# Kernel tuning notes

Hardware: AMD Instinct MI355X
Metric: run time of the kernel (lower is better)

Reference implementation:

```python
import math
import jax
import jax.numpy as jnp
from jax import lax

D_MODEL = 1024
BATCH = 16
SEQ = 2048
DEPTH = 2
DEC_BATCH = 8
DEC_SEQ = 64
PAST_LEN = 4096

CHUNK = 64
EPS = 1e-6
N_BRANCH = 4
D_BR = 512
D_A = 512
G_A = 4
CH_A = D_A // G_A
MLP_CHUNK = 128
D_B = 512
S5_GROUP = 16
G_B = D_B // S5_GROUP
P_B = 64
H_C = 4
DK_C = 64
DV_C = 128
D_C = H_C * DV_C
GATE_RANK = 16
GATE_TAU = 16.0
H_D = 4
DH_D = 64
D_D = H_D * 2 * DH_D
Q_BLOCK = 128
D_FF = 2816
CONV_W = 3
IN_SPLITS = (D_A, D_A, D_B, H_C * DK_C, H_C * DK_C, D_C, GATE_RANK, D_C,
             H_D * 2 * DH_D, H_D * 2 * DH_D, D_D, N_BRANCH * D_MODEL)
N_IN = sum(IN_SPLITS)


def rms_norm(x, g):
    xf = x.astype(jnp.float32)
    y = xf * lax.rsqrt(jnp.mean(xf * xf, axis=-1, keepdims=True) + EPS)
    return (y * g.astype(jnp.float32)).astype(x.dtype)


def split_in(proj):
    pts, acc = [], 0
    for s in IN_SPLITS[:-1]:
        acc += s
        pts.append(acc)
    return jnp.split(proj, pts, axis=-1)


def gmlp_mix(a_u, a_v, v_g, ws, bs):
    B, T, _ = a_u.shape
    u = jax.nn.gelu(a_u)
    v = rms_norm(jax.nn.gelu(a_v), v_g)
    L = min(MLP_CHUNK, T)
    n = T // L
    causal = jnp.tril(jnp.ones((L, L), dtype=bool))
    w = jnp.where(causal, ws[:, :L, :L], 0)
    vg = v.reshape(B, n, L, G_A, CH_A)
    mixed = jnp.einsum('gts,bnsgc->bntgc', w, vg) + jnp.transpose(bs[:, :L])[None, None, :, :, None]
    return u * mixed.reshape(B, T, D_A), v


def _complex_affine_combine(e1, e2):
    a1r, a1i, b1r, b1i = e1
    a2r, a2i, b2r, b2i = e2
    return (a1r * a2r - a1i * a2i, a1r * a2i + a1i * a2r,
            a2r * b1r - a2i * b1i + b2r, a2r * b1i + a2i * b1r + b2i)


def s5_mix(x, h0_re, h0_im, lam_re, lam_im, log_dt, b_re, b_im, c_re, c_im, d_skip, w_glu, b_glu):
    B, T, _ = x.shape
    f32 = jnp.float32
    xf = x.astype(f32)
    lr, li = lam_re.astype(f32), lam_im.astype(f32)
    dt = jnp.exp(log_dt.astype(f32))[:, None]
    mag = jnp.exp(lr * dt)
    ar, ai = mag * jnp.cos(li * dt), mag * jnp.sin(li * dt)
    den = lr * lr + li * li
    nr, ni = ar - 1.0, ai
    kr, ki = (nr * lr + ni * li) / den, (ni * lr - nr * li) / den
    br_, bi_ = b_re.astype(f32), b_im.astype(f32)
    bbar_re = kr[..., None] * br_ - ki[..., None] * bi_
    bbar_im = kr[..., None] * bi_ + ki[..., None] * br_
    xg = xf.reshape(B, T, G_B, S5_GROUP)
    bu_re = jnp.einsum('gpc,btgc->tbgp', bbar_re, xg)
    bu_im = jnp.einsum('gpc,btgc->tbgp', bbar_im, xg)
    a_re = jnp.broadcast_to(ar[None, None], (T, 1, G_B, P_B))
    a_im = jnp.broadcast_to(ai[None, None], (T, 1, G_B, P_B))
    ca_re, ca_im, s_re, s_im = lax.associative_scan(_complex_affine_combine, (a_re, a_im, bu_re, bu_im), axis=0)
    h0r, h0i = h0_re.astype(f32)[None], h0_im.astype(f32)[None]
    h_re = s_re + ca_re * h0r - ca_im * h0i
    h_im = s_im + ca_re * h0i + ca_im * h0r
    y = (jnp.einsum('gcp,tbgp->btgc', c_re.astype(f32), h_re)
         - jnp.einsum('gcp,tbgp->btgc', c_im.astype(f32), h_im))
    y = y.reshape(B, T, D_B) + d_skip.astype(f32) * xf
    z = jax.nn.gelu(y)
    out = z * jax.nn.sigmoid(z @ w_glu.astype(f32) + b_glu.astype(f32))
    return out.astype(x.dtype), h_re[-1], h_im[-1]


def gla_mix(q, k, v, log_a, S0):
    B, T = q.shape[:2]
    L = min(CHUNK, T)
    n = T // L

    def to_chunks(t):
        return t.reshape(B, n, L, H_C, t.shape[-1]).transpose(1, 0, 3, 2, 4)

    causal = jnp.tril(jnp.ones((L, L), dtype=bool))

    def step(S, inp):
        qc, kc, vc, gc = inp
        b = jnp.cumsum(gc, axis=2)
        qe = qc * jnp.exp(b)
        ke = kc * jnp.exp(-b)
        att = jnp.where(causal, jnp.einsum('bhid,bhjd->bhij', qe, ke), 0.0)
        o = jnp.einsum('bhij,bhjv->bhiv', att, vc) + jnp.einsum('bhid,bhdv->bhiv', qe, S)
        bl = b[:, :, -1:, :]
        S_new = (jnp.exp(bl[:, :, 0, :])[..., None] * S
                 + jnp.einsum('bhjd,bhjv->bhdv', kc * jnp.exp(bl - b), vc))
        return S_new, o

    S_fin, o = lax.scan(step, S0, (to_chunks(q), to_chunks(k), to_chunks(v), to_chunks(log_a)))
    return o.transpose(1, 0, 3, 2, 4).reshape(B, T, H_C, DV_C), S_fin


def diff_core(q, k, v, lam, mask):
    s = jnp.einsum('bqhcd,bkhcd->bhcqk', q, k) * (DH_D ** -0.5)
    if mask is not None:
        s = jnp.where(mask, s, -jnp.inf)
    p = jax.nn.softmax(s, axis=-1)
    att = p[:, :, 0] - lam * p[:, :, 1]
    return jnp.einsum('bhqk,bkhv->bqhv', att, v)


def diff_attn_prompt(q, k, v, lam):
    B, T = q.shape[:2]
    nb = T // Q_BLOCK
    qb = q.reshape(B, nb, Q_BLOCK, H_D, 2, DH_D).transpose(1, 0, 2, 3, 4, 5)
    kchunk = jnp.arange(T) // CHUNK

    def one(args):
        qblk, i = args
        qchunk = (i * Q_BLOCK + jnp.arange(Q_BLOCK)) // CHUNK
        mask = kchunk[None, :] <= qchunk[:, None]
        return diff_core(qblk, k, v, lam, mask)

    o = lax.map(one, (qb, jnp.arange(nb)))
    return o.transpose(1, 0, 2, 3, 4).reshape(B, T, H_D, 2 * DH_D)


def conv_ffn(x, prev, w_up, conv_w, conv_b, w_down):
    T = x.shape[1]
    up = x @ w_up
    hp = jnp.concatenate([prev.astype(up.dtype), up], axis=1)
    c = conv_b + sum(conv_w[j] * hp[:, j:j + T] for j in range(CONV_W))
    gate, val = jnp.split(c, 2, axis=-1)
    return (jax.nn.silu(gate) * val) @ w_down, hp[:, T:]


def trunk_layer(x, pl, layer_idx, st, prompt):
    B, T, _ = x.shape
    f32 = jnp.float32
    h = rms_norm(x, pl['norm1_g'])
    (a_u, a_v, s5_in, c_q, c_k, c_v, c_code, c_r,
     d_q, d_k, d_v, gate_logits) = split_in(h @ pl['w_in'])
    ya, v_rows = gmlp_mix(a_u, a_v, pl['gmlp_v_g'], pl['gmlp_ws'], pl['gmlp_bs'])
    yb, ssm_re, ssm_im = s5_mix(s5_in, st['ssm_re'], st['ssm_im'], pl['s5_lam_re'], pl['s5_lam_im'],
                                pl['s5_log_dt'], pl['s5_b_re'], pl['s5_b_im'], pl['s5_c_re'], pl['s5_c_im'],
                                pl['s5_d'], pl['s5_w_glu'], pl['s5_b_glu'])
    qg = c_q.astype(f32).reshape(B, T, H_C, DK_C) * (DK_C ** -0.5)
    kg = c_k.astype(f32).reshape(B, T, H_C, DK_C)
    vg = c_v.astype(f32).reshape(B, T, H_C, DV_C)
    log_a = jax.nn.log_sigmoid((c_code @ pl['gla_w_alpha'] + pl['gla_b_alpha']).astype(f32)) / GATE_TAU
    og, gla_S = gla_mix(qg, kg, vg, log_a.reshape(B, T, H_C, DK_C), st['gla'].astype(f32))
    yc = (rms_norm(og, pl['gla_norm_g']) * jax.nn.silu(c_r.astype(f32).reshape(B, T, H_C, DV_C)))
    yc = yc.reshape(B, T, D_C).astype(x.dtype)
    lam_init = 0.8 - 0.6 * math.exp(-0.3 * layer_idx)
    dl = pl['diff_lambda'].astype(f32)
    lam = jnp.exp(jnp.sum(dl[0] * dl[1])) - jnp.exp(jnp.sum(dl[2] * dl[3])) + lam_init
    dq = rms_norm(d_q.astype(f32).reshape(B, T, H_D, 2, DH_D), pl['diff_qnorm_g'])
    dk = rms_norm(d_k.astype(f32).reshape(B, T, H_D, 2, DH_D), pl['diff_knorm_g'])
    dv = d_v.astype(f32).reshape(B, T, H_D, 2 * DH_D)
    if prompt:
        od = diff_attn_prompt(dq, dk, dv, lam)
    else:
        k_all = jnp.concatenate([st['k'].astype(f32), dk], axis=1)
        v_all = jnp.concatenate([st['v'].astype(f32), dv], axis=1)
        od = diff_core(dq, k_all, v_all, lam, None)
    yd = (rms_norm(od, pl['diff_subln_g']) * (1.0 - lam_init)).reshape(B, T, D_D).astype(x.dtype)
    gl = (gate_logits + pl['b_gate']).reshape(B, T, N_BRANCH, D_MODEL)
    ys = (ya, yb, yc, yd)
    merged = sum(jax.nn.sigmoid(gl[:, :, b]) * (ys[b] @ pl['w_branch'][b]) for b in range(N_BRANCH))
    x = x + merged @ pl['w_out']
    f, conv_rows = conv_ffn(rms_norm(x, pl['norm2_g']), st['ffn_conv'], pl['ffn_w_up'],
                            pl['ffn_conv_w'], pl['ffn_conv_b'], pl['ffn_w_down'])
    x = x + f
    new = dict(diff_k=dk.astype(x.dtype), diff_v=dv.astype(x.dtype), ssm_re=ssm_re.astype(x.dtype),
               ssm_im=ssm_im.astype(x.dtype), gla=gla_S.astype(x.dtype), ffn_conv=conv_rows,
               gmlp_v=v_rows)
    return x, new


def setup_inputs(seed: int = 0) -> dict:
    key = jax.random.key(seed)
    ks = iter(jax.random.split(key, 64))
    f32 = jnp.float32

    def nrm(shape, scale=1.0):
        return scale * jax.random.normal(next(ks), shape, f32)

    def gain(shape):
        return 1.0 + nrm(shape, 0.02)

    return {
        'x_prompt': nrm((BATCH, SEQ, D_MODEL)),
        'x_sample': nrm((DEC_BATCH, DEC_SEQ, D_MODEL)),
        'cache_diff_k': nrm((DEPTH, DEC_BATCH, PAST_LEN, H_D, 2, DH_D)),
        'cache_diff_v': nrm((DEPTH, DEC_BATCH, PAST_LEN, H_D, 2 * DH_D)),
        'state_ssm_re': nrm((DEPTH, DEC_BATCH, G_B, P_B), 0.1),
        'state_ssm_im': nrm((DEPTH, DEC_BATCH, G_B, P_B), 0.1),
        'state_gla': nrm((DEPTH, DEC_BATCH, H_C, DK_C, DV_C), 0.3),
        'state_ffn_conv': nrm((DEPTH, DEC_BATCH, CONV_W - 1, 2 * D_FF)),
        'norm1_g': gain((DEPTH, D_MODEL)),
        'w_in': nrm((DEPTH, D_MODEL, N_IN), D_MODEL ** -0.5),
        'b_gate': nrm((DEPTH, N_BRANCH * D_MODEL), 0.1),
        'gmlp_v_g': gain((DEPTH, D_A)),
        'gmlp_ws': nrm((DEPTH, G_A, MLP_CHUNK, MLP_CHUNK), 0.5 * MLP_CHUNK ** -0.5),
        'gmlp_bs': 1.0 + nrm((DEPTH, G_A, MLP_CHUNK), 0.1),
        's5_lam_re': -0.5 + nrm((DEPTH, G_B, P_B), 0.01),
        's5_lam_im': jnp.pi * jnp.arange(P_B, dtype=f32) + nrm((DEPTH, G_B, P_B), 0.01),
        's5_log_dt': jax.random.uniform(next(ks), (DEPTH, G_B), f32, math.log(1e-3), math.log(1e-1)),
        's5_b_re': nrm((DEPTH, G_B, P_B, S5_GROUP), (2 * S5_GROUP) ** -0.5),
        's5_b_im': nrm((DEPTH, G_B, P_B, S5_GROUP), (2 * S5_GROUP) ** -0.5),
        's5_c_re': nrm((DEPTH, G_B, S5_GROUP, P_B), P_B ** -0.5),
        's5_c_im': nrm((DEPTH, G_B, S5_GROUP, P_B), P_B ** -0.5),
        's5_d': nrm((DEPTH, D_B)),
# ... rest of the reference not shown
```

## Files before the change

kernel.hip:

```cpp
#include <hip/hip_runtime.h>
#include <hip/hip_cooperative_groups.h>
#include <cstdio>
namespace cg = cooperative_groups;

#define LAS __attribute__((address_space(3)))
#define DEV __device__ __forceinline__
typedef unsigned short u16;
typedef short bf16x8 __attribute__((ext_vector_type(8)));
typedef float f32x4 __attribute__((ext_vector_type(4)));
typedef float f32x2 __attribute__((ext_vector_type(2)));
typedef unsigned u32x4 __attribute__((ext_vector_type(4)));
typedef unsigned u32x2 __attribute__((ext_vector_type(2)));

constexpr int MTP = 32768, MT = 33280;
constexpr int NINP = 8960;
constexpr int NMIX = 19;
constexpr int GATE0 = 4864;
constexpr float EPS = 1e-6f;
constexpr float LOG2E = 1.4426950408889634f;

constexpr size_t O_Y = 0, O_DKP = 34078720, O_DVP = 67633152, O_SREP = 101187584, O_SIMP = 101253120, O_GLAP = 101318656,
                 O_FCP = 102367232, O_DKS = 102727680, O_DVS = 103251968, O_SRES = 103776256, O_SIMS = 103809024, O_GLAS = 103841792,
                 O_FCS = 104366080, O_GMV = 104546304;

// ... 11 lines not shown
constexpr size_t W_DKP = W_CODE + (size_t)MT * 16 * 4;
constexpr size_t W_DKS = W_DKP + (size_t)MTP * 512 * 2;
constexpr size_t W_DVTP = W_DKS + (size_t)8 * 4160 * 512 * 2;
constexpr size_t W_DVTS = W_DVTP + (size_t)MTP * 512 * 2;
constexpr size_t W_ROWSQ = W_DVTS + (size_t)8 * 4160 * 512 * 2;
constexpr size_t W_MISC = W_ROWSQ + (size_t)MT * 4;
constexpr size_t W_WIN = W_MISC + 4096;
constexpr size_t W_WBR = W_WIN + (size_t)NINP * 1024 * 2;
constexpr size_t W_WOUT = W_WBR + (size_t)2 * 1024 * 1024 * 2;
constexpr size_t W_WGLU = W_WOUT + (size_t)1024 * 1024 * 2;
constexpr size_t W_WUP = W_WGLU + (size_t)512 * 512 * 2;
constexpr size_t W_WDN = W_WUP + (size_t)5632 * 1024 * 2;
constexpr size_t W_MFS = W_WDN + (size_t)1024 * 2816 * 2;
constexpr size_t W_BAR = W_MFS + (size_t)512 * 1024 * 4;
constexpr size_t W_WM = W_BAR + 16384;
constexpr size_t W_END = W_WM + (size_t)4 * 128 * 128 * 2;
constexpr size_t W_MERGED = W_CQ;
constexpr size_t W_SCR = W_DKP;
constexpr size_t W_ACT = W_P1;
constexpr size_t W_HEAD = W_DVTP;
constexpr size_t W_TAIL = W_HEAD + (size_t)520 * 2 * 5632 * 4;
static_assert(W_TAIL + (size_t)520 * 2 * 5632 * 4 <= W_ROWSQ, "head/tail alias");
static_assert((size_t)MT * 2816 * 2 <= W_CQ - W_P1, "act alias");

struct Params { const float* in[38]; float* out; unsigned char* ws; };
typedef const __attribute__((address_space(4))) Params CP;

DEV int tid_o() { int t = threadIdx.x; asm volatile("" : "+v"(t)); return t; }
DEV int bid_o() { int t = blockIdx.x; asm volatile("" : "+s"(t)); return t; }
DEV float bf2f(u16 v) { return __uint_as_float(((unsigned)v) << 16); }
typedef __bf16 b16x2 __attribute__((ext_vector_type(2)));
// ... 126 lines not shown
#undef PG8_LDB
#undef PG8_MMA
#undef PG8_WAIT_V
#undef PG8_WAIT_L
#undef PG8_BAR
#undef PG8_SCHED
}
}
using pg8::GUnit;
typedef f32x4 AccT[2][2][4][2];

#define FOR_AM _Pragma("unroll") for (int ai = 0; ai < 2; ++ai) _Pragma("unroll") for (int m = 0; m < 4; ++m)
#define FOR_BN _Pragma("unroll") for (int bj = 0; bj < 2; ++bj) _Pragma("unroll") for (int n = 0; n < 2; ++n)

struct EpiIn {
    int l; float* out; unsigned char* ws; const float* qg; const float* kg;
    DEV void operator()(const AccT& acc, const GUnit& u, int wr, int wc, int fr, int fq) const {
        const int pn = u.pn; const bool smp = u.pm >= 128;
        const int rowb = u.pm * 256 + wr * 64 + fr;
        const int ct0 = wc * 32 + 4 * fq;
        u16* P1 = (u16*)(ws + W_P1); u16* P2 = (u16*)(ws + W_P2);
        if (pn < 2) {
            FOR_AM { const int row = rowb + ai * 128 + m * 16; FOR_BN { f32x4 v = acc[ai][bj][m][n];
                for (int e = 0; e < 4; ++e) v[e] = fgelu(v[e]);
                *(u32x2*)(P1 + (size_t)row * 1024 + pn * 256 + ct0 + bj * 128 + n * 16) = pk4(v); } }
        } else if (pn < 4 || pn == 8 || pn == 9 || pn == 16 || pn == 17) {
            const int kind = pn < 4 ? 0 : (pn < 10 ? 1 : 2);
            const int cseg = (pn & 1) * 256;
            u16* dstT; int T, toff = 0;
            if (kind == 0) { dstT = (u16*)(ws + W_GVT) + (smp ? (size_t)16 * 512 * 2048 : 0); T = smp ? 64 : 2048; }
            else if (kind == 1) { dstT = (u16*)(ws + W_CVT) + (smp ? (size_t)16 * 512 * 2048 : 0); T = smp ? 64 : 2048; }
            else { dstT = (u16*)(ws + (smp ? W_DVTS : W_DVTP)); T = smp ? 4160 : 2048; toff = smp ? 4096 : 0; }
            float* rowsq = (float*)(ws + W_ROWSQ);
            FOR_AM { const int row = rowb + ai * 128 + m * 16;
                int b, t; if (smp) { const int rs = row - MTP; b = rs >> 6; t = rs & 63; } else { b = row >> 11; t = row & 2047; }
                float ss = 0.f;
                FOR_BN { f32x4 v = acc[ai][bj][m][n]; const int cc = cseg + ct0 + bj * 128 + n * 16;
                    if (kind == 0) { for (int e = 0; e < 4; ++e) { v[e] = fgelu(v[e]); ss += v[e] * v[e]; } }
                    if (kind == 2) { float* o = smp ? out + O_DVS + (size_t)l * 262144 + (size_t)(row - MTP) * 512 + cc : out + O_DVP + (size_t)l * 16777216 + (size_t)row * 512 + cc;
                        *(f32x4*)o = v; }
                    for (int e = 0; e < 4; ++e) dstT[((size_t)b * 512 + cc + e) * T + toff + t] = f2bf(v[e]); }
                if (kind == 0) { ss = red_fq(ss); if (fq == 0) atomicAdd(rowsq + row, ss); } }
        } else if (pn < 6) {
            u16* S5 = (u16*)(ws + W_S5);
            FOR_AM { const int row = rowb + ai * 128 + m * 16; FOR_BN {
                *(u32x2*)(S5 + (size_t)row * 512 + (pn - 4) * 256 + ct0 + bj * 128 + n * 16) = pk4(acc[ai][bj][m][n]); } }
        } else if (pn < 8) {
            u16* D = (u16*)(ws + (pn == 6 ? W_CQ : W_CK)); const float sc = pn == 6 ? 0.125f : 1.f;
            FOR_AM { const int row = rowb + ai * 128 + m * 16; FOR_BN {
                *(u32x2*)(D + (size_t)row * 256 + ct0 + bj * 128 + n * 16) = pk4(acc[ai][bj][m][n] * sc); } }
        } else if (pn < 12) {
            FOR_AM { const int row = rowb + ai * 128 + m * 16; FOR_BN { f32x4 v = acc[ai][bj][m][n];
                for (int e = 0; e < 4; ++e) v[e] = fsilu(v[e]);
                *(u32x2*)(P2 + (size_t)row * 1024 + (pn - 10) * 256 + ct0 + bj * 128 + n * 16) = pk4(v); } }
        } else if (pn < 16) {
            const bool isq = pn < 14; const int hh = 4 * (pn & 1) + wc; const float* g = isq ? qg : kg;
            f32x4 gv[2][2];
            FOR_BN gv[bj][n] = *(const f32x4*)(g + 32 * bj + 16 * n + 4 * fq);
            FOR_AM { const int row = rowb + ai * 128 + m * 16;
                float ss = 0.f;
                FOR_BN { const f32x4 v = acc[ai][bj][m][n]; ss += v[0] * v[0] + v[1] * v[1] + v[2] * v[2] + v[3] * v[3]; }
                ss = red_fq(ss);
                float rs = __builtin_amdgcn_rsqf(ss * (1.f / 64.f) + EPS);
                if (isq) { rs *= 0.125f * LOG2E;
                    FOR_BN { *(u32x2*)(P2 + (size_t)row * 1024 + 512 + hh * 64 + 32 * bj + 16 * n + 4 * fq) = pk4(acc[ai][bj][m][n] * rs * gv[bj][n]); }
                } else {
                    float* o; u16* kb;
                    if (smp) { const int rs_ = row - MTP; o = out + O_DKS + (size_t)l * 262144 + (size_t)rs_ * 512; kb = (u16*)(ws + W_DKS) + ((size_t)(rs_ >> 6) * 4160 + 4096 + (rs_ & 63)) * 512; }
                    else { o = out + O_DKP + (size_t)l * 16777216 + (size_t)row * 512; kb = (u16*)(ws + W_DKP) + (size_t)row * 512; }
                    FOR_BN { const f32x4 v = acc[ai][bj][m][n] * rs * gv[bj][n]; const int d = hh * 64 + 32 * bj + 16 * n + 4 * fq;
                        *(f32x4*)(o + d) = v; *(u32x2*)(kb + d) = pk4(v); } } }
        } else {
            if (wc == 0) { float* C = (float*)(ws + W_CODE);
                FOR_AM { const int row = rowb + ai * 128 + m * 16; *(f32x4*)(C + (size_t)row * 16 + 4 * fq) = acc[ai][0][m][0]; } }
        }
    }
};

struct EpiGlu {
    unsigned char* ws; const float* bias;
    DEV void operator()(const AccT& acc, const GUnit& u, int wr, int wc, int fr, int fq) const {
        const u16* Z = (const u16*)(ws + W_S5); u16* P1 = (u16*)(ws + W_P1);
        const int rowb = u.pm * 256 + wr * 64 + fr, cb = u.pn * 256 + wc * 32 + 4 * fq;
        FOR_AM { const int row = rowb + ai * 128 + m * 16; FOR_BN { const int col = cb + bj * 128 + n * 16;
            const f32x4 bv = *(const f32x4*)(bias + col); const u32x2 zz = *(const u32x2*)(Z + (size_t)row * 512 + col);
            f32x4 z; z[0] = __uint_as_float(zz.x << 16); z[1] = __uint_as_float(zz.x & 0xffff0000u); z[2] = __uint_as_float(zz.y << 16); z[3] = __uint_as_float(zz.y & 0xffff0000u);
            f32x4 v = acc[ai][bj][m][n] + bv;
            for (int e = 0; e < 4; ++e) v[e] = z[e] * fsigmoid(v[e]);
            *(u32x2*)(P1 + (size_t)row * 1024 + 512 + col) = pk4(v); } }
// ... 4 lines not shown
    pg8::TileOrder T; unsigned char* ws;
    DEV void fill(GUnit& u, int pm, int pn, int b, int sub) const {
        u.pm = pm; u.pn = pn;
        if (sub) { u.nt = 16; u.A = (const char*)ws + W_H + (size_t)pm * 256 * 2048; u.B = (const char*)ws + W_WIN + (size_t)(GATE0 + b * 1024 + pn * 256) * 2048; }
        else { u.nt = 8; u.A = (const char*)ws + (b < 2 ? W_P1 : W_P2) + (size_t)pm * 256 * 2048 + (b & 1) * 1024;
               u.B = (const char*)ws + W_WBR + (size_t)(b >> 1) * 1024 * 2048 + (size_t)pn * 256 * 2048 + (b & 1) * 1024; }
    }
    DEV bool next(int i, GUnit& u) const {
        int pm, pn;
        if (T.tile(i >> 3, pm, pn)) { const int s = i & 7; u.kind = s; fill(u, pm, pn, s >> 1, s & 1); return true; }
        const int i0 = (T.nwg - T.c + T.G - 1) / T.G; const int jj = i - 8 * i0; const int job = (jj >> 1) * T.G + T.c; if (job >= 32) return false;
        const int tile = job >> 2, b = job & 3; u.kind = 8 + 2 * b + (jj & 1); fill(u, 128 + (tile >> 2), tile & 3, b, jj & 1); return true;
    }
};
struct EpiMerge {
    unsigned char* ws; const float* bgate;
    DEV void operator()(const AccT& acc, const GUnit& u, int wr, int wc, int fr, int fq) const {
        u32x4* sT = (u32x4*)(ws + W_SCR) + (size_t)bid_o() * 16 * 512 + tid_o();
        u32x4* sS = (u32x4*)(ws + W_SCR + (size_t)32 * 1024 * 1024) + (size_t)bid_o() * 16 * 512 + tid_o();
        const int s = u.kind & 7, b = s >> 1; const bool smp = u.kind >= 8;
        if (!(s & 1)) {
#pragma unroll
            for (int q = 0; q < 16; ++q) { const int ai = q >> 3, bj = (q >> 2) & 1, m = q & 3; const u32x2 lo = pk4(acc[ai][bj][m][0]), hi = pk4(acc[ai][bj][m][1]);
                u32x4 w; w.x = lo.x; w.y = lo.y; w.z = hi.x; w.w = hi.y; sT[q * 512] = w; }
        } else {
            u16* MG = (u16*)(ws + W_MERGED);
            const int rowb = u.pm * 256 + wr * 64 + fr, cb = u.pn * 256 + wc * 32 + 4 * fq;
            f32x4 bvv[2][2];
#pragma unroll
            for (int bj = 0; bj < 2; ++bj)
#pragma unroll
                for (int n = 0; n < 2; ++n) bvv[bj][n] = *(const f32x4*)(bgate + b * 1024 + cb + bj * 128 + n * 16);
#pragma unroll
            for (int q = 0; q < 16; ++q) { const int ai = q >> 3, bj = (q >> 2) & 1, m = q & 3; __builtin_amdgcn_sched_barrier(0);
                const u32x4 tw = sT[q * 512]; u32x4 sw = (u32x4){0u, 0u, 0u, 0u}; if (b > 0 && !smp) sw = sS[q * 512];
                const unsigned tws[4] = {tw.x, tw.y, tw.z, tw.w}; const unsigned sws[4] = {sw.x, sw.y, sw.z, sw.w};
                f32x4 r[2];
#pragma unroll
                for (int n = 0; n < 2; ++n) { const f32x4 bv = bvv[bj][n];
                    f32x4 v = acc[ai][bj][m][n] + bv;
#pragma unroll
                    for (int e = 0; e < 4; ++e) { const unsigned tt = tws[n * 2 + (e >> 1)], st = sws[n * 2 + (e >> 1)];
                        const float tv = (e & 1) ? __uint_as_float(tt & 0xffff0000u) : __uint_as_float(tt << 16);
                        const float sv = (e & 1) ? __uint_as_float(st & 0xffff0000u) : __uint_as_float(st << 16);
                        v[e] = fsigmoid(v[e]) * tv + sv; }
                    r[n] = v; }
                if (smp) { float* mf = (float*)(ws + W_MFS) + (size_t)(rowb + ai * 128 + m * 16 - MTP) * 1024 + cb + bj * 128;
#pragma unroll
                    for (int n = 0; n < 2; ++n)
#pragma unroll
                        for (int e = 0; e < 4; ++e) atomicAdd(mf + n * 16 + e, r[n][e]); }
                else if (b < 3) { const u32x2 lo = pk4(r[0]), hi = pk4(r[1]); u32x4 w; w.x = lo.x; w.y = lo.y; w.z = hi.x; w.w = hi.y; sS[q * 512] = w; }
                else { const int row = rowb + ai * 128 + m * 16;
#pragma unroll
                    for (int n = 0; n < 2; ++n) *(u32x2*)(MG + (size_t)row * 1024 + cb + bj * 128 + n * 16) = pk4(r[n]); } }
        }
    }
};

struct EpiRes {
    float* xb; const float* xin_p; const float* xin_s;
    DEV void operator()(const AccT& acc, const GUnit& u, int wr, int wc, int fr, int fq) const {
        const int rowb = u.pm * 256 + wr * 64 + fr, cb = u.pn * 256 + wc * 32 + 4 * fq;
        if (u.kind == 1) {
            FOR_AM { const int row = rowb + ai * 128 + m * 16; FOR_BN { float* d = xb + (size_t)row * 1024 + cb + bj * 128 + n * 16;
#pragma unroll
                for (int e = 0; e < 4; ++e) atomicAdd(d + e, acc[ai][bj][m][n][e]); } }
            return; }
        FOR_AM { const int row = rowb + ai * 128 + m * 16;
            const float* src = xin_p ? (row < MTP ? xin_p + (size_t)row * 1024 : xin_s + (size_t)(row - MTP) * 1024) : xb + (size_t)row * 1024;
            FOR_BN { const int col = cb + bj * 128 + n * 16; *(f32x4*)(xb + (size_t)row * 1024 + col) = *(const f32x4*)(src + col) + acc[ai][bj][m][n]; } }
    }
};

DEV float dpp_prev1(float cur, float prevm) {
    const int o = __builtin_amdgcn_update_dpp(0, __float_as_int(prevm), 0x121, 0xf, 0xf, false);
    return __int_as_float(__builtin_amdgcn_update_dpp(o, __float_as_int(cur), 0x111, 0xf, 0xf, false));
}
DEV float dpp_prev2(float cur, float prevm) {
    const int o = __builtin_amdgcn_update_dpp(0, __float_as_int(prevm), 0x122, 0xf, 0xf, false);
    return __int_as_float(__builtin_amdgcn_update_dpp(o, __float_as_int(cur), 0x112, 0xf, 0xf, false));
}
struct EpiUp {
    unsigned char* ws; const float* cw; const float* cbias;
    DEV void operator()(const AccT& acc, const GUnit& u, int wr, int wc, int fr, int fq) const {
        u16* ACT = (u16*)(ws + W_ACT); float* HEAD = (float*)(ws + W_HEAD); float* TAIL = (float*)(ws + W_TAIL);
        const int f0 = u.pn * 128 + wc * 32 + 4 * fq;
#pragma unroll
        for (int n = 0; n < 2; ++n) { const int f = f0 + n * 16;
            f32x4 w0[2], w1[2], w2[2], bb[2];
#pragma unroll
            for (int bj = 0; bj < 2; ++bj) { const int ff = bj * 2816 + f; w0[bj] = *(const f32x4*)(cw + ff); w1[bj] = *(const f32x4*)(cw + 5632 + ff); w2[bj] = *(const f32x4*)(cw + 11264 + ff); bb[bj] = *(const f32x4*)(cbias + ff); }
#pragma unroll
            for (int ai = 0; ai < 2; ++ai) {
                const int slab = u.pm * 4 + ai * 2 + wr;
#pragma unroll
                for (int m = 0; m < 4; ++m) {
                    f32x4 c[2];
#pragma unroll
                    for (int bj = 0; bj < 2; ++bj) { const f32x4 cur = acc[ai][bj][m][n]; const f32x4 pm_ = acc[ai][bj][m ? m - 1 : 0][n];
#pragma unroll
                        for (int e = 0; e < 4; ++e) { const float p1 = dpp_prev1(cur[e], pm_[e]), p2 = dpp_prev2(cur[e], pm_[e]);
                            c[bj][e] = bb[bj][e] + w2[bj][e] * cur[e] + w1[bj][e] * p1 + w0[bj][e] * p2; } }
                    if (m > 0 || fr >= 2) { f32x4 a; for (int e = 0; e < 4; ++e) a[e] = fsilu(c[0][e]) * c[1][e];
                        *(u32x2*)(ACT + (size_t)(slab * 64 + m * 16 + fr) * 2816 + f) = pk4(a); }
                    if (m == 0 && fr < 2) { for (int bj = 0; bj < 2; ++bj) *(f32x4*)(HEAD + ((size_t)slab * 2 + fr) * 5632 + bj * 2816 + f) = acc[ai][bj][0][n]; }
                    if (m == 3 && fr >= 14) { for (int bj = 0; bj < 2; ++bj) *(f32x4*)(TAIL + ((size_t)slab * 2 + fr - 14) * 5632 + bj * 2816 + f) = acc[ai][bj][3][n]; }
                } } }
    }
};

template <int MAP> DEV int src_col(int j) {
    if (MAP == 0) return j;
    if (MAP == 1) {
        const int tile = j >> 8, tc = j & 255;
        if (tile < 10) return j;
        if (tile < 12) return j + 16;
        if (tile < 16) { const int perm = ((tc >> 5) & 3) * 64 + (tc >> 7) * 32 + (tc & 31); return (tile < 14 ? 3088 : 3600) + (tile & 1) * 256 + perm; }
        if (tile < 18) return j + 16;
        if (tile == 18) return tc < 16 ? 2560 + tc : -1;
        return 4624 + (j - GATE0);
    }
    { const int q = j >> 8, tc = j & 255; return tc < 128 ? 128 * q + tc : 2816 + 128 * q + (tc - 128); }
}
template <int MAP> DEV void conv_T(u16* dst, int dst_ld, int K, int Nd, const float* src, int src_ld, int gt, int GT) {
    const int total = Nd * (K >> 3);
    for (int idx = gt; idx < total; idx += GT) { const int j = idx % Nd, kb = idx / Nd; const int sc = src_col<MAP>(j);
        float v[8];
#pragma unroll
        for (int i = 0; i < 8; ++i) v[i] = sc >= 0 ? src[(size_t)(kb * 8 + i) * src_ld + sc] : 0.f;
        u32x4 w; w.x = pk2(v[0], v[1]); w.y = pk2(v[2], v[3]); w.z = pk2(v[4], v[5]); w.w = pk2(v[6], v[7]);
        *(u32x4*)(dst + (size_t)j * dst_ld + kb * 8) = w; }
}
DEV void norm_rows(const float* xp, const float* xs, const float* g, u16* H) {
    const int tid = tid_o(); const int lane = tid & 63; const int gw = bid_o() * 8 + (tid >> 6), GW = gridDim.x * 8;
    f32x4 gv[4];
#pragma unroll
    for (int i = 0; i < 4; ++i) gv[i] = *(const f32x4*)(g + (lane + 64 * i) * 4);
    for (int row = gw; row < MT; row += GW) {
        const float* src = row < MTP ? xp + (size_t)row * 1024 : xs + (size_t)(row - MTP) * 1024;
        f32x4 v[4]; float ss = 0.f;
#pragma unroll
        for (int i = 0; i < 4; ++i) { v[i] = *(const f32x4*)(src + (lane + 64 * i) * 4); ss += v[i][0] * v[i][0] + v[i][1] * v[i][1] + v[i][2] * v[i][2] + v[i][3] * v[i][3]; }
        ss = wave_sum(ss); const float rs = __builtin_amdgcn_rsqf(ss * (1.f / 1024.f) + EPS);
#pragma unroll
        for (int i = 0; i < 4; ++i) *(u32x2*)(H + (size_t)row * 1024 + (lane + 64 * i) * 4) = pk4(v[i] * rs * gv[i]);
    }
}

DEV void phaseA(CP& p, int l) {
    unsigned char* ws = p.ws;
    const int gt = bid_o() * 512 + tid_o(), GT = gridDim.x * 512;
    conv_T<1>((u16*)(ws + W_WIN), 1024, 1024, NINP, p.in[9] + (size_t)l * 1024 * 8720, 8720, gt, GT);
    for (int b = 0; b < 4; ++b) conv_T<0>((u16*)(ws + W_WBR) + (size_t)(b >> 1) * 1024 * 1024 + (b & 1) * 512, 1024, 512, 1024, p.in[31] + (size_t)(l * 4 + b) * 512 * 1024, 1024, gt, GT);
    conv_T<0>((u16*)(ws + W_WOUT), 1024, 1024, 1024, p.in[32] + (size_t)l * 1024 * 1024, 1024, gt, GT);
    conv_T<0>((u16*)(ws + W_WGLU), 512, 512, 512, p.in[22] + (size_t)l * 512 * 512, 512, gt, GT);
    conv_T<2>((u16*)(ws + W_WUP), 1024, 1024, 5632, p.in[34] + (size_t)l * 1024 * 5632, 5632, gt, GT);
    conv_T<0>((u16*)(ws + W_WDN), 2816, 2816, 1024, p.in[37] + (size_t)l * 2816 * 1024, 1024, gt, GT);
    for (int b = 0; b < 8; ++b) conv_T<0>((u16*)(ws + W_DVTS) + (size_t)b * 512 * 4160, 4160, 4096, 512, p.in[3] + ((size_t)(l * 8 + b) * 4096) * 512, 512, gt, GT);
    {
        const float* ck = p.in[2] + (size_t)l * 8 * 4096 * 512; u16* dk = (u16*)(ws + W_DKS);
        for (int idx = gt; idx < 8 * 4096 * 64; idx += GT) { const int b = idx >> 18, rem = idx & 262143, key = rem >> 6, c8 = (rem & 63) * 8;
            const f32x4 a = *(const f32x4*)(ck + ((size_t)(b * 4096 + key)) * 512 + c8), c = *(const f32x4*)(ck + ((size_t)(b * 4096 + key)) * 512 + c8 + 4);
            u32x4 w; w.x = pk2(a[0], a[1]); w.y = pk2(a[2], a[3]); w.z = pk2(c[0], c[1]); w.w = pk2(c[2], c[3]);
            *(u32x4*)(dk + ((size_t)b * 4160 + key) * 512 + c8) = w; }
    }
    { float* rq = (float*)(ws + W_ROWSQ); for (int i = gt; i < MT; i += GT) rq[i] = 0.f; }
    { const float* wsp = p.in[12] + (size_t)l * 4 * 128 * 128; u16* wm = (u16*)(ws + W_WM); for (int i = gt; i < 4 * 128 * 128; i += GT) { const int t = (i >> 7) & 127, s2 = i & 127; wm[i] = f2bf(s2 <= t ? wsp[i] : 0.f); } }
    { f32x4* mf = (f32x4*)(ws + W_MFS); for (int i = gt; i < 512 * 256; i += GT) mf[i] = (f32x4){0.f, 0.f, 0.f, 0.f}; }
    if (l == 0) { const f32x4* xs = (const f32x4*)p.in[1]; f32x4* xo = (f32x4*)(p.out + (size_t)MTP * 1024); for (int i = gt; i < 512 * 256; i += GT) xo[i] = xs[i]; }
    if (gt == 0) {
        unsigned* misc = (unsigned*)(ws + W_MISC); misc[l] = 0u;
        const float* dl = p.in[29] + l * 256; float s1 = 0.f, s2 = 0.f;
        for (int i = 0; i < 64; ++i) { s1 += dl[i] * dl[64 + i]; s2 += dl[128 + i] * dl[192 + i]; }
        const float lam_init = 0.8f - 0.6f * expf(-0.3f * (float)l);
        ((float*)misc)[8 + 2 * l] = expf(s1) - expf(s2) + lam_init; ((float*)misc)[9 + 2 * l] = lam_init;
    }
    if (l == 0) norm_rows(p.in[0], p.in[1], p.in[8], (u16*)(ws + W_H));
    else norm_rows(p.out, p.out + (size_t)MTP * 1024, p.in[8] + 1024, (u16*)(ws + W_H));
}

DEV void attn_item(CP& p, int l, LAS unsigned char* lds, int grp, int b, int h, int qp) {
    unsigned char* ws = p.ws;
    const int tid = tid_o(), w = tid >> 6, lane = tid & 63, fr = lane & 15, fq = lane >> 4, c = w >> 2, qs = w & 3;
    const int Tk = grp ? 4160 : 2048, nkv = grp ? 65 : 2 * qp + 2;
    const int nact = grp ? (qs < 2 ? 65 : 0) : (qs < 2 ? nkv - 1 : nkv);
    const int rowbase = grp ? MTP + b * 64 : b * 2048 + qp * 128;
    const u16* Kb = grp ? (const u16*)(ws + W_DKS) + (size_t)b * 4160 * 512 : (const u16*)(ws + W_DKP) + (size_t)b * 2048 * 512;
    const u16* Vb = grp ? (const u16*)(ws + W_DVTS) + ((size_t)b * 512 + h * 128) * 4160 : (const u16*)(ws + W_DVTP) + ((size_t)b * 512 + h * 128) * 2048;
    u16* P2 = (u16*)(ws + W_P2);
    bf16x8 qf[2][2];
    if (nact > 0) {
#pragma unroll
        for (int r = 0; r < 2; ++r)
// ... 490 lines not shown
    volatile LAS unsigned* xb_st = (volatile LAS unsigned*)(lds + 160 * 1024 - 32);
    if (threadIdx.x == 0) { xb_st[0] = 0u; xb_st[1] = 0u; }
    __syncthreads();
    const XcdBarrier xbar = xcd_barrier_post((unsigned*)(((CP*)__builtin_amdgcn_kernarg_segment_ptr())->ws + W_BAR), xb_st);
#define GSYNC() xcd_barrier(xbar)
#pragma unroll 1
    for (int l = 0; l < 2; ++l) {
        CP* pp = (CP*)__builtin_amdgcn_kernarg_segment_ptr(); asm volatile("" : "+s"(pp)); CP& p = *pp; unsigned char* ws = p.ws; const int G = gridDim.x, c = bid_o();
#ifndef SKIP_A
        phaseA(p, l);
#endif
        if (l == 0) grid.sync(); else GSYNC();
#ifndef SKIP_B
        {
            pg8::PlainSched S; S.T.init(130, NMIX, G, c); S.A = (const char*)ws + W_H; S.B = (const char*)ws + W_WIN; S.ld = 1024; S.nt = 16;
            EpiIn E; E.l = l; E.out = p.out; E.ws = ws; E.qg = p.in[27] + l * 64; E.kg = p.in[28] + l * 64;
            pg8::gemm_phase(lds, 1024, S, E);
        }
#endif
        GSYNC();
#ifndef SKIP_C
        phaseMix(p, l, lds);
#endif
        GSYNC();
#ifndef SKIP_D
        {
            pg8::PlainSched S; S.T.init(130, 2, G, c); S.A = (const char*)ws + W_S5; S.B = (const char*)ws + W_WGLU; S.ld = 512; S.nt = 8;
            EpiGlu E; E.ws = ws; E.bias = p.in[23] + l * 512;
            pg8::gemm_phase(lds, 512, S, E);
        }
#endif
        GSYNC();
#ifndef SKIP_E
        {
            MergeSched S; S.T.init(128, 4, G, c); S.ws = ws;
            EpiMerge E; E.ws = ws; E.bgate = p.in[10] + l * 4096;
            pg8::gemm_phase(lds, 1024, S, E);
        }
#endif
        GSYNC();
        {
            const f32x4* mf = (const f32x4*)(ws + W_MFS); u16* mg = (u16*)(ws + W_MERGED) + (size_t)MTP * 1024;
            for (int i = c * 512 + tid_o(); i < 512 * 256; i += G * 512) *(u32x2*)(mg + (size_t)i * 4) = pk4(mf[i]);
        }
        GSYNC();
#ifndef SKIP_F
        {
            pg8::TailSched S; S.T.init(128, 4, G, c); S.A = (const char*)ws + W_MERGED; S.B = (const char*)ws + W_WOUT; S.ld = 1024; S.nt = 16; S.npiece = 4; S.ntp = 4;
            EpiRes E; E.xb = p.out; E.xin_p = l == 0 ? p.in[0] : nullptr; E.xin_s = l == 0 ? p.in[1] : nullptr;
            pg8::gemm_phase(lds, 1024, S, E);
        }
#endif
        GSYNC();
#ifndef SKIP_G
        norm_rows(p.out, p.out + (size_t)MTP * 1024, p.in[33] + l * 1024, (u16*)(ws + W_H));
#endif
        GSYNC();
#ifndef SKIP_H
        {
            pg8::PlainSched S; S.T.init(130, 22, G, c); S.A = (const char*)ws + W_H; S.B = (const char*)ws + W_WUP; S.ld = 1024; S.nt = 16;
            EpiUp E; E.ws = ws; E.cw = p.in[35] + (size_t)l * 3 * 5632; E.cbias = p.in[36] + (size_t)l * 5632;
            pg8::gemm_phase(lds, 1024, S, E);
        }
#endif
        GSYNC();
#ifndef SKIP_I
        phaseFix(p, l);
#endif
        GSYNC();
#ifndef SKIP_J
        {
            pg8::TailSched S; S.T.init(128, 4, G, c); S.A = (const char*)ws + W_ACT; S.B = (const char*)ws + W_WDN; S.ld = 2816; S.nt = 44; S.npiece = 11; S.ntp = 4;
            EpiRes E; E.xb = p.out; E.xin_p = nullptr; E.xin_s = nullptr;
            pg8::gemm_phase(lds, 2816, S, E);
        }
#endif
        GSYNC();
    }
}

extern "C" void kernel_launch(void* const* d_in, const int* in_sizes, int n_in, void* d_out, int out_size, void* d_ws, size_t ws_size, hipStream_t stream) {
    constexpr int LDS_BYTES = 160 * 1024;
    static int grid_blocks = 0;
    if (!grid_blocks) {
        int dev = 0, cus = 0, per_cu = 0;
        hipGetDevice(&dev);
        hipDeviceGetAttribute(&cus, hipDeviceAttributeMultiprocessorCount, dev);
        hipFuncSetAttribute((const void*)mega, hipFuncAttributeMaxDynamicSharedMemorySize, LDS_BYTES);
// ... 14 lines not shown
```

Baseline: 5.096 ms.

## Fold RMSNorm gains into weights and apply row scale in GEMM epilogues

```diff
diff --git a/kernel.hip b/kernel.hip
--- a/kernel.hip
+++ b/kernel.hip
@@ -49,7 +49,8 @@
 constexpr size_t W_MFS = W_WDN + (size_t)1024 * 2816 * 2;
 constexpr size_t W_BAR = W_MFS + (size_t)512 * 1024 * 4;
 constexpr size_t W_WM = W_BAR + 16384;
-constexpr size_t W_END = W_WM + (size_t)4 * 128 * 128 * 2;
+constexpr size_t W_RS = W_WM + (size_t)4 * 128 * 128 * 2;
+constexpr size_t W_END = W_RS + (size_t)4 * MT * 4;
 constexpr size_t W_MERGED = W_CQ;
 constexpr size_t W_SCR = W_DKP;
 constexpr size_t W_ACT = W_P1;
@@ -206,14 +207,16 @@
 #define FOR_BN _Pragma("unroll") for (int bj = 0; bj < 2; ++bj) _Pragma("unroll") for (int n = 0; n < 2; ++n)
 
 struct EpiIn {
-    int l; float* out; unsigned char* ws; const float* qg; const float* kg;
+    int l; float* out; unsigned char* ws; const float* qg; const float* kg; const float* rs1;
     DEV void operator()(const AccT& acc, const GUnit& u, int wr, int wc, int fr, int fq) const {
         const int pn = u.pn; const bool smp = u.pm >= 128;
         const int rowb = u.pm * 256 + wr * 64 + fr;
         const int ct0 = wc * 32 + 4 * fq;
         u16* P1 = (u16*)(ws + W_P1); u16* P2 = (u16*)(ws + W_P2);
+        float rsx[2][4];
+        FOR_AM rsx[ai][m] = __builtin_amdgcn_rsqf(rs1[rowb + ai * 128 + m * 16] * (1.f / 1024.f) + EPS);
         if (pn < 2) {
-            FOR_AM { const int row = rowb + ai * 128 + m * 16; FOR_BN { f32x4 v = acc[ai][bj][m][n];
+            FOR_AM { const int row = rowb + ai * 128 + m * 16; FOR_BN { f32x4 v = (acc[ai][bj][m][n] * rsx[ai][m]);
                 for (int e = 0; e < 4; ++e) v[e] = fgelu(v[e]);
                 *(u32x2*)(P1 + (size_t)row * 1024 + pn * 256 + ct0 + bj * 128 + n * 16) = pk4(v); } }
         } else if (pn < 4 || pn == 8 || pn == 9 || pn == 16 || pn == 17) {
@@ -227,7 +230,7 @@
             FOR_AM { const int row = rowb + ai * 128 + m * 16;
                 int b, t; if (smp) { const int rs = row - MTP; b = rs >> 6; t = rs & 63; } else { b = row >> 11; t = row & 2047; }
                 float ss = 0.f;
-                FOR_BN { f32x4 v = acc[ai][bj][m][n]; const int cc = cseg + ct0 + bj * 128 + n * 16;
+                FOR_BN { f32x4 v = (acc[ai][bj][m][n] * rsx[ai][m]); const int cc = cseg + ct0 + bj * 128 + n * 16;
                     if (kind == 0) { for (int e = 0; e < 4; ++e) { v[e] = fgelu(v[e]); ss += v[e] * v[e]; } }
                     if (kind == 2) { float* o = smp ? out + O_DVS + (size_t)l * 262144 + (size_t)(row - MTP) * 512 + cc : out + O_DVP + (size_t)l * 16777216 + (size_t)row * 512 + cc;
                         *(f32x4*)o = v; }
@@ -236,13 +239,13 @@
         } else if (pn < 6) {
             u16* S5 = (u16*)(ws + W_S5);
             FOR_AM { const int row = rowb + ai * 128 + m * 16; FOR_BN {
-                *(u32x2*)(S5 + (size_t)row * 512 + (pn - 4) * 256 + ct0 + bj * 128 + n * 16) = pk4(acc[ai][bj][m][n]); } }
+                *(u32x2*)(S5 + (size_t)row * 512 + (pn - 4) * 256 + ct0 + bj * 128 + n * 16) = pk4((acc[ai][bj][m][n] * rsx[ai][m])); } }
         } else if (pn < 8) {
             u16* D = (u16*)(ws + (pn == 6 ? W_CQ : W_CK)); const float sc = pn == 6 ? 0.125f : 1.f;
             FOR_AM { const int row = rowb + ai * 128 + m * 16; FOR_BN {
-                *(u32x2*)(D + (size_t)row * 256 + ct0 + bj * 128 + n * 16) = pk4(acc[ai][bj][m][n] * sc); } }
+                *(u32x2*)(D + (size_t)row * 256 + ct0 + bj * 128 + n * 16) = pk4((acc[ai][bj][m][n] * rsx[ai][m]) * sc); } }
         } else if (pn < 12) {
-            FOR_AM { const int row = rowb + ai * 128 + m * 16; FOR_BN { f32x4 v = acc[ai][bj][m][n];
+            FOR_AM { const int row = rowb + ai * 128 + m * 16; FOR_BN { f32x4 v = (acc[ai][bj][m][n] * rsx[ai][m]);
                 for (int e = 0; e < 4; ++e) v[e] = fsilu(v[e]);
                 *(u32x2*)(P2 + (size_t)row * 1024 + (pn - 10) * 256 + ct0 + bj * 128 + n * 16) = pk4(v); } }
         } else if (pn < 16) {
@@ -251,20 +254,20 @@
             FOR_BN gv[bj][n] = *(const f32x4*)(g + 32 * bj + 16 * n + 4 * fq);
             FOR_AM { const int row = rowb + ai * 128 + m * 16;
                 float ss = 0.f;
-                FOR_BN { const f32x4 v = acc[ai][bj][m][n]; ss += v[0] * v[0] + v[1] * v[1] + v[2] * v[2] + v[3] * v[3]; }
+                FOR_BN { const f32x4 v = (acc[ai][bj][m][n] * rsx[ai][m]); ss += v[0] * v[0] + v[1] * v[1] + v[2] * v[2] + v[3] * v[3]; }
                 ss = red_fq(ss);
                 float rs = __builtin_amdgcn_rsqf(ss * (1.f / 64.f) + EPS);
                 if (isq) { rs *= 0.125f * LOG2E;
-                    FOR_BN { *(u32x2*)(P2 + (size_t)row * 1024 + 512 + hh * 64 + 32 * bj + 16 * n + 4 * fq) = pk4(acc[ai][bj][m][n] * rs * gv[bj][n]); }
+                    FOR_BN { *(u32x2*)(P2 + (size_t)row * 1024 + 512 + hh * 64 + 32 * bj + 16 * n + 4 * fq) = pk4((acc[ai][bj][m][n] * rsx[ai][m]) * rs * gv[bj][n]); }
                 } else {
                     float* o; u16* kb;
                     if (smp) { const int rs_ = row - MTP; o = out + O_DKS + (size_t)l * 262144 + (size_t)rs_ * 512; kb = (u16*)(ws + W_DKS) + ((size_t)(rs_ >> 6) * 4160 + 4096 + (rs_ & 63)) * 512; }
                     else { o = out + O_DKP + (size_t)l * 16777216 + (size_t)row * 512; kb = (u16*)(ws + W_DKP) + (size_t)row * 512; }
-                    FOR_BN { const f32x4 v = acc[ai][bj][m][n] * rs * gv[bj][n]; const int d = hh * 64 + 32 * bj + 16 * n + 4 * fq;
+                    FOR_BN { const f32x4 v = (acc[ai][bj][m][n] * rsx[ai][m]) * rs * gv[bj][n]; const int d = hh * 64 + 32 * bj + 16 * n + 4 * fq;
                         *(f32x4*)(o + d) = v; *(u32x2*)(kb + d) = pk4(v); } } }
         } else {
             if (wc == 0) { float* C = (float*)(ws + W_CODE);
-                FOR_AM { const int row = rowb + ai * 128 + m * 16; *(f32x4*)(C + (size_t)row * 16 + 4 * fq) = acc[ai][0][m][0]; } }
+                FOR_AM { const int row = rowb + ai * 128 + m * 16; *(f32x4*)(C + (size_t)row * 16 + 4 * fq) = acc[ai][0][m][0] * rsx[ai][m]; } }
         }
     }
 };
@@ -299,7 +302,7 @@
     }
 };
 struct EpiMerge {
-    unsigned char* ws; const float* bgate;
+    unsigned char* ws; const float* bgate; const float* rs1;
     DEV void operator()(const AccT& acc, const GUnit& u, int wr, int wc, int fr, int fq) const {
         u32x4* sT = (u32x4*)(ws + W_SCR) + (size_t)bid_o() * 16 * 512 + tid_o();
         u32x4* sS = (u32x4*)(ws + W_SCR + (size_t)32 * 1024 * 1024) + (size_t)bid_o() * 16 * 512 + tid_o();
@@ -316,6 +319,8 @@
             for (int bj = 0; bj < 2; ++bj)
 #pragma unroll
                 for (int n = 0; n < 2; ++n) bvv[bj][n] = *(const f32x4*)(bgate + b * 1024 + cb + bj * 128 + n * 16);
+            float rsx[2][4];
+            FOR_AM rsx[ai][m] = __builtin_amdgcn_rsqf(rs1[rowb + ai * 128 + m * 16] * (1.f / 1024.f) + EPS);
 #pragma unroll
             for (int q = 0; q < 16; ++q) { const int ai = q >> 3, bj = (q >> 2) & 1, m = q & 3; __builtin_amdgcn_sched_barrier(0);
                 const u32x4 tw = sT[q * 512]; u32x4 sw = (u32x4){0u, 0u, 0u, 0u}; if (b > 0 && !smp) sw = sS[q * 512];
@@ -323,7 +328,7 @@
                 f32x4 r[2];
 #pragma unroll
                 for (int n = 0; n < 2; ++n) { const f32x4 bv = bvv[bj][n];
-                    f32x4 v = acc[ai][bj][m][n] + bv;
+                    f32x4 v = acc[ai][bj][m][n] * rsx[ai][m] + bv;
 #pragma unroll
                     for (int e = 0; e < 4; ++e) { const unsigned tt = tws[n * 2 + (e >> 1)], st = sws[n * 2 + (e >> 1)];
                         const float tv = (e & 1) ? __uint_as_float(tt & 0xffff0000u) : __uint_as_float(tt << 16);
@@ -344,17 +349,27 @@
 };
 
 struct EpiRes {
-    float* xb; const float* xin_p; const float* xin_s;
+    const float* xin;
+    u16* xb;
+    float* yout;
+    float* rsacc;
+    float* yfull;
     DEV void operator()(const AccT& acc, const GUnit& u, int wr, int wc, int fr, int fq) const {
         const int rowb = u.pm * 256 + wr * 64 + fr, cb = u.pn * 256 + wc * 32 + 4 * fq;
         if (u.kind == 1) {
-            FOR_AM { const int row = rowb + ai * 128 + m * 16; FOR_BN { float* d = xb + (size_t)row * 1024 + cb + bj * 128 + n * 16;
+            FOR_AM { const int row = rowb + ai * 128 + m * 16; FOR_BN { float* d = yfull + (size_t)row * 1024 + cb + bj * 128 + n * 16;
 #pragma unroll
                 for (int e = 0; e < 4; ++e) atomicAdd(d + e, acc[ai][bj][m][n][e]); } }
             return; }
-        FOR_AM { const int row = rowb + ai * 128 + m * 16;
-            const float* src = xin_p ? (row < MTP ? xin_p + (size_t)row * 1024 : xin_s + (size_t)(row - MTP) * 1024) : xb + (size_t)row * 1024;
-            FOR_BN { const int col = cb + bj * 128 + n * 16; *(f32x4*)(xb + (size_t)row * 1024 + col) = *(const f32x4*)(src + col) + acc[ai][bj][m][n]; } }
+        FOR_AM { const int row = rowb + ai * 128 + m * 16; float ss = 0.f;
+            FOR_BN { const int col = cb + bj * 128 + n * 16; f32x4 x;
+                if (xin) x = *(const f32x4*)(xin + (size_t)row * 1024 + col);
+                else { const u32x2 xx = *(const u32x2*)(xb + (size_t)row * 1024 + col);
+                    x[0] = __uint_as_float(xx.x << 16); x[1] = __uint_as_float(xx.x & 0xffff0000u); x[2] = __uint_as_float(xx.y << 16); x[3] = __uint_as_float(xx.y & 0xffff0000u); }
+                const f32x4 v = x + acc[ai][bj][m][n];
+                if (yout) *(f32x4*)(yout + (size_t)row * 1024 + col) = v; else *(u32x2*)(xb + (size_t)row * 1024 + col) = pk4(v);
+                ss += v[0] * v[0] + v[1] * v[1] + v[2] * v[2] + v[3] * v[3]; }
+            if (rsacc) { ss = red_fq(ss); if (fq == 0) atomicAdd(rsacc + row, ss); } }
     }
 };
 
@@ -367,9 +382,11 @@
     return __int_as_float(__builtin_amdgcn_update_dpp(o, __float_as_int(cur), 0x112, 0xf, 0xf, false));
 }
 struct EpiUp {
-    unsigned char* ws; const float* cw; const float* cbias;
+    unsigned char* ws; const float* cw; const float* cbias; const float* rs2;
     DEV void operator()(const AccT& acc, const GUnit& u, int wr, int wc, int fr, int fq) const {
         u16* ACT = (u16*)(ws + W_ACT); float* HEAD = (float*)(ws + W_HEAD); float* TAIL = (float*)(ws + W_TAIL);
+        float rsx[2][4];
+        FOR_AM rsx[ai][m] = __builtin_amdgcn_rsqf(rs2[u.pm * 256 + wr * 64 + fr + ai * 128 + m * 16] * (1.f / 1024.f) + EPS);
         const int f0 = u.pn * 128 + wc * 32 + 4 * fq;
 #pragma unroll
         for (int n = 0; n < 2; ++n) { const int f = f0 + n * 16;
@@ -383,14 +400,14 @@
                 for (int m = 0; m < 4; ++m) {
                     f32x4 c[2];
 #pragma unroll
-                    for (int bj = 0; bj < 2; ++bj) { const f32x4 cur = acc[ai][bj][m][n]; const f32x4 pm_ = acc[ai][bj][m ? m - 1 : 0][n];
+                    for (int bj = 0; bj < 2; ++bj) { const f32x4 cur = acc[ai][bj][m][n] * rsx[ai][m]; const f32x4 pm_ = acc[ai][bj][m ? m - 1 : 0][n] * rsx[ai][m ? m - 1 : 0];
 #pragma unroll
                         for (int e = 0; e < 4; ++e) { const float p1 = dpp_prev1(cur[e], pm_[e]), p2 = dpp_prev2(cur[e], pm_[e]);
                             c[bj][e] = bb[bj][e] + w2[bj][e] * cur[e] + w1[bj][e] * p1 + w0[bj][e] * p2; } }
                     if (m > 0 || fr >= 2) { f32x4 a; for (int e = 0; e < 4; ++e) a[e] = fsilu(c[0][e]) * c[1][e];
                         *(u32x2*)(ACT + (size_t)(slab * 64 + m * 16 + fr) * 2816 + f) = pk4(a); }
-                    if (m == 0 && fr < 2) { for (int bj = 0; bj < 2; ++bj) *(f32x4*)(HEAD + ((size_t)slab * 2 + fr) * 5632 + bj * 2816 + f) = acc[ai][bj][0][n]; }
-                    if (m == 3 && fr >= 14) { for (int bj = 0; bj < 2; ++bj) *(f32x4*)(TAIL + ((size_t)slab * 2 + fr - 14) * 5632 + bj * 2816 + f) = acc[ai][bj][3][n]; }
+                    if (m == 0 && fr < 2) { for (int bj = 0; bj < 2; ++bj) *(f32x4*)(HEAD + ((size_t)slab * 2 + fr) * 5632 + bj * 2816 + f) = acc[ai][bj][0][n] * rsx[ai][0]; }
+                    if (m == 3 && fr >= 14) { for (int bj = 0; bj < 2; ++bj) *(f32x4*)(TAIL + ((size_t)slab * 2 + fr - 14) * 5632 + bj * 2816 + f) = acc[ai][bj][3][n] * rsx[ai][3]; }
                 } } }
     }
 };
@@ -408,39 +425,39 @@
     }
     { const int q = j >> 8, tc = j & 255; return tc < 128 ? 128 * q + tc : 2816 + 128 * q + (tc - 128); }
 }
-template <int MAP> DEV void conv_T(u16* dst, int dst_ld, int K, int Nd, const float* src, int src_ld, int gt, int GT) {
+template <int MAP> DEV void conv_T(u16* dst, int dst_ld, int K, int Nd, const float* src, int src_ld, int gt, int GT, const float* gain = nullptr) {
     const int total = Nd * (K >> 3);
     for (int idx = gt; idx < total; idx += GT) { const int j = idx % Nd, kb = idx / Nd; const int sc = src_col<MAP>(j);
         float v[8];
 #pragma unroll
         for (int i = 0; i < 8; ++i) v[i] = sc >= 0 ? src[(size_t)(kb * 8 + i) * src_ld + sc] : 0.f;
+        if (gain) {
+#pragma unroll
+            for (int i = 0; i < 8; ++i) v[i] *= gain[kb * 8 + i]; }
         u32x4 w; w.x = pk2(v[0], v[1]); w.y = pk2(v[2], v[3]); w.z = pk2(v[4], v[5]); w.w = pk2(v[6], v[7]);
         *(u32x4*)(dst + (size_t)j * dst_ld + kb * 8) = w; }
 }
-DEV void norm_rows(const float* xp, const float* xs, const float* g, u16* H) {
+DEV void raw_rows(const float* xp, const float* xs, int r0, int r1, u16* XB, float* RS) {
     const int tid = tid_o(); const int lane = tid & 63; const int gw = bid_o() * 8 + (tid >> 6), GW = gridDim.x * 8;
-    f32x4 gv[4];
-#pragma unroll
-    for (int i = 0; i < 4; ++i) gv[i] = *(const f32x4*)(g + (lane + 64 * i) * 4);
-    for (int row = gw; row < MT; row += GW) {
+    for (int row = r0 + gw; row < r1; row += GW) {
         const float* src = row < MTP ? xp + (size_t)row * 1024 : xs + (size_t)(row - MTP) * 1024;
         f32x4 v[4]; float ss = 0.f;
 #pragma unroll
         for (int i = 0; i < 4; ++i) { v[i] = *(const f32x4*)(src + (lane + 64 * i) * 4); ss += v[i][0] * v[i][0] + v[i][1] * v[i][1] + v[i][2] * v[i][2] + v[i][3] * v[i][3]; }
-        ss = wave_sum(ss); const float rs = __builtin_amdgcn_rsqf(ss * (1.f / 1024.f) + EPS);
-#pragma unroll
-        for (int i = 0; i < 4; ++i) *(u32x2*)(H + (size_t)row * 1024 + (lane + 64 * i) * 4) = pk4(v[i] * rs * gv[i]);
+        ss = wave_sum(ss); if (lane == 0) RS[row] = ss;
+#pragma unroll
+        for (int i = 0; i < 4; ++i) *(u32x2*)(XB + (size_t)row * 1024 + (lane + 64 * i) * 4) = pk4(v[i]);
     }
 }
 
 DEV void phaseA(CP& p, int l) {
     unsigned char* ws = p.ws;
     const int gt = bid_o() * 512 + tid_o(), GT = gridDim.x * 512;
-    conv_T<1>((u16*)(ws + W_WIN), 1024, 1024, NINP, p.in[9] + (size_t)l * 1024 * 8720, 8720, gt, GT);
+    conv_T<1>((u16*)(ws + W_WIN), 1024, 1024, NINP, p.in[9] + (size_t)l * 1024 * 8720, 8720, gt, GT, p.in[8] + l * 1024);
     for (int b = 0; b < 4; ++b) conv_T<0>((u16*)(ws + W_WBR) + (size_t)(b >> 1) * 1024 * 1024 + (b & 1) * 512, 1024, 512, 1024, p.in[31] + (size_t)(l * 4 + b) * 512 * 1024, 1024, gt, GT);
     conv_T<0>((u16*)(ws + W_WOUT), 1024, 1024, 1024, p.in[32] + (size_t)l * 1024 * 1024, 1024, gt, GT);
     conv_T<0>((u16*)(ws + W_WGLU), 512, 512, 512, p.in[22] + (size_t)l * 512 * 512, 512, gt, GT);
-    conv_T<2>((u16*)(ws + W_WUP), 1024, 1024, 5632, p.in[34] + (size_t)l * 1024 * 5632, 5632, gt, GT);
+    conv_T<2>((u16*)(ws + W_WUP), 1024, 1024, 5632, p.in[34] + (size_t)l * 1024 * 5632, 5632, gt, GT, p.in[33] + l * 1024);
     conv_T<0>((u16*)(ws + W_WDN), 2816, 2816, 1024, p.in[37] + (size_t)l * 2816 * 1024, 1024, gt, GT);
     for (int b = 0; b < 8; ++b) conv_T<0>((u16*)(ws + W_DVTS) + (size_t)b * 512 * 4160, 4160, 4096, 512, p.in[3] + ((size_t)(l * 8 + b) * 4096) * 512, 512, gt, GT);
     {
@@ -461,8 +478,10 @@
         const float lam_init = 0.8f - 0.6f * expf(-0.3f * (float)l);
         ((float*)misc)[8 + 2 * l] = expf(s1) - expf(s2) + lam_init; ((float*)misc)[9 + 2 * l] = lam_init;
     }
-    if (l == 0) norm_rows(p.in[0], p.in[1], p.in[8], (u16*)(ws + W_H));
-    else norm_rows(p.out, p.out + (size_t)MTP * 1024, p.in[8] + 1024, (u16*)(ws + W_H));
+    { float* RS = (float*)(ws + W_RS);
+      for (int i = gt; i < MT; i += GT) { RS[(size_t)(l * 2 + 1) * MT + i] = 0.f; if (l == 0) RS[(size_t)2 * MT + i] = 0.f; }
+      if (l == 0) raw_rows(p.in[0], p.in[1], 0, MT, (u16*)(ws + W_H), RS);
+      else raw_rows(nullptr, p.out + (size_t)MTP * 1024, MTP, MT, (u16*)(ws + W_H), RS + (size_t)2 * MT); }
 }
 
 DEV void attn_item(CP& p, int l, LAS unsigned char* lds, int grp, int b, int h, int qp) {
@@ -983,7 +1002,7 @@
 #ifndef SKIP_B
         {
             pg8::PlainSched S; S.T.init(130, NMIX, G, c); S.A = (const char*)ws + W_H; S.B = (const char*)ws + W_WIN; S.ld = 1024; S.nt = 16;
-            EpiIn E; E.l = l; E.out = p.out; E.ws = ws; E.qg = p.in[27] + l * 64; E.kg = p.in[28] + l * 64;
+            EpiIn E; E.l = l; E.out = p.out; E.ws = ws; E.qg = p.in[27] + l * 64; E.kg = p.in[28] + l * 64; E.rs1 = (const float*)(ws + W_RS) + (size_t)(l * 2) * MT;
             pg8::gemm_phase(lds, 1024, S, E);
         }
 #endif
@@ -1003,7 +1022,7 @@
 #ifndef SKIP_E
         {
             MergeSched S; S.T.init(128, 4, G, c); S.ws = ws;
-            EpiMerge E; E.ws = ws; E.bgate = p.in[10] + l * 4096;
+            EpiMerge E; E.ws = ws; E.bgate = p.in[10] + l * 4096; E.rs1 = (const float*)(ws + W_RS) + (size_t)(l * 2) * MT;
             pg8::gemm_phase(lds, 1024, S, E);
         }
 #endif
@@ -1016,19 +1035,19 @@
 #ifndef SKIP_F
         {
             pg8::TailSched S; S.T.init(128, 4, G, c); S.A = (const char*)ws + W_MERGED; S.B = (const char*)ws + W_WOUT; S.ld = 1024; S.nt = 16; S.npiece = 4; S.ntp = 4;
-            EpiRes E; E.xb = p.out; E.xin_p = l == 0 ? p.in[0] : nullptr; E.xin_s = l == 0 ? p.in[1] : nullptr;
+            EpiRes E; E.xin = l == 0 ? p.in[0] : nullptr; E.xb = (u16*)(ws + W_H); E.yout = nullptr; E.rsacc = (float*)(ws + W_RS) + (size_t)(l * 2 + 1) * MT; E.yfull = p.out;
             pg8::gemm_phase(lds, 1024, S, E);
         }
 #endif
         GSYNC();
 #ifndef SKIP_G
-        norm_rows(p.out, p.out + (size_t)MTP * 1024, p.in[33] + l * 1024, (u16*)(ws + W_H));
+        raw_rows(nullptr, p.out + (size_t)MTP * 1024, MTP, MT, (u16*)(ws + W_H), (float*)(ws + W_RS) + (size_t)(l * 2 + 1) * MT);
 #endif
         GSYNC();
 #ifndef SKIP_H
         {
             pg8::PlainSched S; S.T.init(130, 22, G, c); S.A = (const char*)ws + W_H; S.B = (const char*)ws + W_WUP; S.ld = 1024; S.nt = 16;
-            EpiUp E; E.ws = ws; E.cw = p.in[35] + (size_t)l * 3 * 5632; E.cbias = p.in[36] + (size_t)l * 5632;
+            EpiUp E; E.ws = ws; E.cw = p.in[35] + (size_t)l * 3 * 5632; E.cbias = p.in[36] + (size_t)l * 5632; E.rs2 = (const float*)(ws + W_RS) + (size_t)(l * 2 + 1) * MT;
             pg8::gemm_phase(lds, 1024, S, E);
         }
 #endif
@@ -1040,7 +1059,7 @@
 #ifndef SKIP_J
         {
             pg8::TailSched S; S.T.init(128, 4, G, c); S.A = (const char*)ws + W_ACT; S.B = (const char*)ws + W_WDN; S.ld = 2816; S.nt = 44; S.npiece = 11; S.ntp = 4;
-            EpiRes E; E.xb = p.out; E.xin_p = nullptr; E.xin_s = nullptr;
+            EpiRes E; E.xin = nullptr; E.xb = (u16*)(ws + W_H); E.yout = l == 1 ? p.out : nullptr; E.rsacc = l == 0 ? (float*)(ws + W_RS) + (size_t)2 * MT : nullptr; E.yfull = p.out;
             pg8::gemm_phase(lds, 2816, S, E);
         }
 #endif
```

Result: faster. 4.990 ms (-2.1%).
